# Kernel optimization log

Measured on AMD Instinct MI355X. Metric: run time of the kernel, lower is better.

The kernel has to match this reference:

```python
import jax, jax.numpy as jnp
from jax import lax

D_MODEL = 1024
BATCH = 4
SEQ = 4096
DEPTH = 2
DEC_BATCH = 16
DEC_SEQ = 16

CHUNK = 64
N_META = 16
A_HEADS = 8
A_HEAD_DIM = 64
A_WIDTH = A_HEADS * A_HEAD_DIM
A_DECAY_LORA = 64
A_AAA_LORA = 64
A_GATE_LORA = 128
A_COLS = 3 * A_WIDTH + A_DECAY_LORA + A_AAA_LORA + A_GATE_LORA
B_HEADS = 4
B_HEAD_DIM = 128
B_WIDTH = B_HEADS * B_HEAD_DIM
B_CONV = 4
B_COLS = 4 * B_WIDTH + 2 * B_HEADS
D_MIX = A_WIDTH + B_WIDTH
D_IN = A_COLS + B_COLS
D_FF = 2816
FFN_CONV = 3
RMS_EPS = 1e-6
GN_EPS = 64e-5


def rmsnorm(x, g):
    xf = x.astype(jnp.float32)
    y = xf * lax.rsqrt(jnp.mean(xf * xf, axis=-1, keepdims=True) + RMS_EPS)
    return (y * g.astype(jnp.float32)).astype(x.dtype)


def causal_dwconv(x, buf, w, b):
    K = w.shape[0]
    T = x.shape[1]
    xp = jnp.concatenate([buf.astype(x.dtype), x], axis=1)
    y = sum(w[j] * xp[:, j:j + T] for j in range(K)) + b
    return y, xp[:, T:]


def rwkv7_mix(p, shift_prev, S0, mu, w0, w2, a0, a2, g2, k_k, k_a, r_k, ln_w, ln_b):
    Bn, T, _ = p.shape
    prev = jnp.concatenate([shift_prev[:, None].astype(p.dtype), p[:, :-1]], axis=1)
    pm = (p + (prev - p) * mu).astype(jnp.float32)
    i1, i2, i3 = A_WIDTH, 2 * A_WIDTH, 3 * A_WIDTH
    i4, i5 = i3 + A_DECAY_LORA, i3 + A_DECAY_LORA + A_AAA_LORA
    r, k, v = pm[..., :i1], pm[..., i1:i2], pm[..., i2:i3]
    wl, al, gl = pm[..., i3:i4], pm[..., i4:i5], pm[..., i5:]
    w = -jax.nn.softplus(-(w0 + jnp.tanh(wl) @ w2)) - 0.5
    decay = jnp.exp(-jnp.exp(w))
    a = jax.nn.sigmoid(a0 + al @ a2)
    g = jax.nn.sigmoid(gl) @ g2
    hd = lambda t: t.reshape(Bn, T, A_HEADS, A_HEAD_DIM)
    r, k, v, decay, a = hd(r), hd(k), hd(v), hd(decay), hd(a)
    kk = k * k_k.reshape(A_HEADS, A_HEAD_DIM)
    kk = kk * lax.rsqrt(jnp.sum(kk * kk, axis=-1, keepdims=True) + 1e-12)
    k = k * (1.0 + (a - 1.0) * k_a.reshape(A_HEADS, A_HEAD_DIM))

    def step(S, inp):
        r_t, k_t, v_t, w_t, kk_t, a_t = inp
        sa = jnp.einsum('bhvk,bhk->bhv', S, -kk_t)
        S = (S * w_t[:, :, None, :] + sa[..., None] * (kk_t * a_t)[:, :, None, :]
             + v_t[..., None] * k_t[:, :, None, :])
        return S, jnp.einsum('bhvk,bhk->bhv', S, r_t)

    xs = tuple(jnp.moveaxis(t, 1, 0) for t in (r, k, v, decay, kk, a))
    S_new, y = lax.scan(step, S0.astype(jnp.float32), xs)
    y = jnp.moveaxis(y, 0, 1)
    mean = jnp.mean(y, axis=-1, keepdims=True)
    var = jnp.mean(jnp.square(y - mean), axis=-1, keepdims=True)
    y = ((y - mean) * lax.rsqrt(var + GN_EPS)).reshape(Bn, T, A_WIDTH) * ln_w + ln_b
    bonus = jnp.sum(r * k * r_k.reshape(A_HEADS, A_HEAD_DIM), axis=-1, keepdims=True) * v
    y = (y + bonus.reshape(Bn, T, A_WIDTH)) * g
    return y, p[:, -1], S_new


def mlstm_block(state, blk):
    C, n, m = state
    q, k, v, li, lf = blk
    L = q.shape[2]
    b = jnp.cumsum(lf, axis=-1)
    causal = jnp.tril(jnp.ones((L, L), dtype=bool))
    Dm = jnp.where(causal, b[..., :, None] - b[..., None, :] + li[..., None, :], -jnp.inf)
    inter = b + m[..., None]
    mt = jnp.maximum(inter, jnp.max(Dm, axis=-1))
    wi = jnp.exp(Dm - mt[..., None])
    wo = jnp.exp(inter - mt)
    s = jnp.einsum('bhtd,bhjd->bhtj', q, k) * wi
    num = wo[..., None] * jnp.einsum('bhtd,bhde->bhte', q, C) + jnp.einsum('bhtj,bhje->bhte', s, v)
    den = wo * jnp.einsum('bhtd,bhd->bht', q, n) + jnp.sum(s, axis=-1)
    h = num / jnp.maximum(jnp.abs(den), jnp.exp(-mt))[..., None]
    m_new = mt[..., -1]
    ws = jnp.exp(b[..., -1:] - b + li - m_new[..., None])
    dec = jnp.exp(b[..., -1] + m - m_new)
    C_new = dec[..., None, None] * C + jnp.einsum('bhj,bhjd,bhje->bhde', ws, k, v)
    n_new = dec[..., None] * n + jnp.einsum('bhj,bhjd->bhd', ws, k)
    return (C_new, n_new, m_new), h


def mlstm_seq(state, q, k, v, li, lf, lead):
    Bn, H, T, d = q.shape
    state, h0 = mlstm_block(state, (q[:, :, :lead], k[:, :, :lead], v[:, :, :lead], li[:, :, :lead], lf[:, :, :lead]))
    rest = T - lead
    if rest == 0:
        return state, h0
    nb = rest // CHUNK

    def blocks(t):
        t = t[:, :, lead:]
        t = t.reshape(t.shape[:2] + (nb, CHUNK) + t.shape[3:])
        return jnp.moveaxis(t, 2, 0)

    state, hs = lax.scan(mlstm_block, state, (blocks(q), blocks(k), blocks(v), blocks(li), blocks(lf)))
    hs = jnp.moveaxis(hs, 0, 2).reshape(Bn, H, rest, d)
    return state, jnp.concatenate([h0, hs], axis=2)


def mlstm_mix(p, conv_buf, C0, n0, m0, conv_w, conv_b, i_bias, f_bias, hn_w, lead):
    Bn, T, _ = p.shape
    qk, conv_new = causal_dwconv(p[..., :2 * B_WIDTH], conv_buf, conv_w, conv_b)
    qk = jax.nn.silu(qk.astype(jnp.float32))
    pf = p.astype(jnp.float32)
    v = pf[..., 2 * B_WIDTH:3 * B_WIDTH]
    o = pf[..., 3 * B_WIDTH:4 * B_WIDTH]
    gates = pf[..., 4 * B_WIDTH:]
    li = gates[..., :B_HEADS] + i_bias
    lf = jax.nn.log_sigmoid(gates[..., B_HEADS:] + f_bias)
    hd = lambda t: jnp.moveaxis(t.reshape(Bn, T, B_HEADS, B_HEAD_DIM), 2, 1)
    q = hd(qk[..., :B_WIDTH])
    k = hd(qk[..., B_WIDTH:]) * (B_HEAD_DIM ** -0.5)
    v = hd(v)
    li, lf = jnp.moveaxis(li, 2, 1), jnp.moveaxis(lf, 2, 1)
    (C, n, m), h = mlstm_seq((C0.astype(jnp.float32), n0.astype(jnp.float32), m0.astype(jnp.float32)),
                             q, k, v, li, lf, lead)
    h = jnp.moveaxis(h, 1, 2)
    h = h * lax.rsqrt(jnp.mean(h * h, axis=-1, keepdims=True) + RMS_EPS)
    h = h.reshape(Bn, T, B_WIDTH) * hn_w * jax.nn.sigmoid(o)
    return h, conv_new, C, n, m


def layer(x, st, w, lead):
    shift0, S0, bconv0, C0, n0, m0, fconv0 = st
    (norm_mix, w_in, a_mu, a_w0, a_w2, a_a0, a_a2, a_g2, a_k_k, a_k_a, a_r_k, a_ln_w, a_ln_b,
     b_conv_w, b_conv_b, b_i_bias, b_f_bias, b_hn_w, w_out, norm_ffn, w_up, ffn_conv_w, ffn_conv_b, w_down) = w
    h = rmsnorm(x, norm_mix)
    p = h @ w_in
    ya, shift1, S1 = rwkv7_mix(p[..., :A_COLS], shift0, S0, a_mu, a_w0, a_w2, a_a0, a_a2, a_g2,
                               a_k_k, a_k_a, a_r_k, a_ln_w, a_ln_b)
    yb, bconv1, C1, n1, m1 = mlstm_mix(p[..., A_COLS:], bconv0, C0, n0, m0, b_conv_w, b_conv_b,
                                       b_i_bias, b_f_bias, b_hn_w, lead)
    x = x + jnp.concatenate([ya, yb], axis=-1).astype(x.dtype) @ w_out
    h2 = rmsnorm(x, norm_ffn)
    ug = h2 @ w_up
    u, fconv1 = causal_dwconv(ug[..., :D_FF], fconv0, ffn_conv_w, ffn_conv_b)
    x = x + (jax.nn.silu(u) * ug[..., D_FF:]) @ w_down
    return x, (shift1, S1, bconv1, C1, n1, m1, fconv1)


def zero_states(b, dtype):
    f32 = jnp.float32
    return (jnp.zeros((b, A_COLS), dtype), jnp.zeros((b, A_HEADS, A_HEAD_DIM, A_HEAD_DIM), f32),
            jnp.zeros((b, B_CONV - 1, 2 * B_WIDTH), dtype), jnp.zeros((b, B_HEADS, B_HEAD_DIM, B_HEAD_DIM), f32),
            jnp.zeros((b, B_HEADS, B_HEAD_DIM), f32), jnp.zeros((b, B_HEADS), f32),
            jnp.zeros((b, FFN_CONV - 1, D_FF), dtype))


def trunk(x, states, layer_weights, lead):
    outs = []
    for l in range(DEPTH):
        st = zero_states(x.shape[0], x.dtype) if states is None else tuple(s[l] for s in states)
        x, new_st = layer(x, st, tuple(t[l] for t in layer_weights), lead)
        outs.append(new_st)
    return x, tuple(jnp.stack([o[i] for o in outs]) for i in range(7))


def setup_inputs(seed: int = 0) -> dict:
    key = jax.random.key(seed)
    ks = iter(jax.random.split(key, 40))
    nrm = lambda shape, s=1.0: s * jax.random.normal(next(ks), shape, jnp.float32)
    uni = lambda shape, lo, hi: jax.random.uniform(next(ks), shape, jnp.float32, lo, hi)
    L = DEPTH
    return {
        "x_prompt": nrm((BATCH, SEQ, D_MODEL)),
        "x_sample": nrm((DEC_BATCH, DEC_SEQ, D_MODEL)),
        "state_rwkv_shift": nrm((L, DEC_BATCH, A_COLS)),
        "state_rwkv_wkv": nrm((L, DEC_BATCH, A_HEADS, A_HEAD_DIM, A_HEAD_DIM), 0.3),
        "state_mlstm_conv": nrm((L, DEC_BATCH, B_CONV - 1, 2 * B_WIDTH)),
        "state_mlstm_C": nrm((L, DEC_BATCH, B_HEADS, B_HEAD_DIM, B_HEAD_DIM), 0.1),
        "state_mlstm_n": nrm((L, DEC_BATCH, B_HEADS, B_HEAD_DIM), 0.3),
        "state_mlstm_m": nrm((L, DEC_BATCH, B_HEADS), 1.0),
        "state_ffn_conv": nrm((L, DEC_BATCH, FFN_CONV - 1, D_FF)),
        "meta_tokens": nrm((N_META, D_MODEL)),
        "norm_mix": 1.0 + nrm((L, D_MODEL), 0.02),
        "w_in": nrm((L, D_MODEL, D_IN), D_MODEL ** -0.5),
        "a_mu": uni((L, A_COLS), 0.0, 1.0),
        "a_w0": uni((L, A_WIDTH), -6.0, -1.0),
        "a_w2": nrm((L, A_DECAY_LORA, A_WIDTH), 0.1),
        "a_a0": nrm((L, A_WIDTH), 0.5),
        "a_a2": nrm((L, A_AAA_LORA, A_WIDTH), A_AAA_LORA ** -0.5),
        "a_g2": nrm((L, A_GATE_LORA, A_WIDTH), A_GATE_LORA ** -0.5),
        "a_k_k": 0.85 + nrm((L, A_WIDTH), 0.05),
        "a_k_a": 1.0 + nrm((L, A_WIDTH), 0.05),
        "a_r_k": nrm((L, A_WIDTH), 0.1),
        "a_ln_w": 1.0 + nrm((L, A_WIDTH), 0.02),
        "a_ln_b": nrm((L, A_WIDTH), 0.02),
        "b_conv_w": nrm((L, B_CONV, 2 * B_WIDTH), B_CONV ** -0.5),
        "b_conv_b": nrm((L, 2 * B_WIDTH), 0.02),
        "b_i_bias": nrm((L, B_HEADS), 0.1),
        "b_f_bias": 3.0 + nrm((L, B_HEADS), 0.5),
        "b_hn_w": 1.0 + nrm((L, B_WIDTH), 0.02),
        "w_out": nrm((L, D_MIX, D_MODEL), D_MIX ** -0.5),
        "norm_ffn": 1.0 + nrm((L, D_MODEL), 0.02),
        "w_up": nrm((L, D_MODEL, 2 * D_FF), D_MODEL ** -0.5),
        "ffn_conv_w": nrm((L, FFN_CONV, D_FF), FFN_CONV ** -0.5),
        "ffn_conv_b": nrm((L, D_FF), 0.02),
        "w_down": nrm((L, D_FF, D_MODEL), D_FF ** -0.5),
        "norm_final": 1.0 + nrm((D_MODEL,), 0.02),
    }


def reference(x_prompt, x_sample, state_rwkv_shift, state_rwkv_wkv, state_mlstm_conv, state_mlstm_C,
              state_mlstm_n, state_mlstm_m, state_ffn_conv, meta_tokens, norm_mix, w_in, a_mu, a_w0, a_w2,
# ... rest of the reference not shown
```

## Files before the change

### kernel.hip

```cpp
#define PROBE_SYNC 0
#define PROBE_MIXA 0
#define PROBE_MIXC 0
#define PROBE_GEMM 0
#define PROBE_ML 0
#define PROBE_PRO 0
#define PROBE_OUT 0
#define PROBE_DOWN 0
#define PROBE_FIX 0
#define PROBE_P1 0
#define PROBE_P3 0
#define PROBE_SCAN 0
#include <hip/hip_runtime.h>
#include <hip/hip_cooperative_groups.h>
#include <cstdio>
#include <cstdint>
namespace cg = cooperative_groups;

#define LAS __attribute__((address_space(3)))
#define GAS __attribute__((address_space(1)))
typedef unsigned short bf16_t;
typedef short bf16x8 __attribute__((ext_vector_type(8)));
typedef float f32x4 __attribute__((ext_vector_type(4)));
typedef unsigned u32x4 __attribute__((ext_vector_type(4)));
typedef unsigned u32x2 __attribute__((ext_vector_type(2)));
// ... 547 lines not shown
  if (chunk == 0) return (const GAS bf16_t*)(p.ws + WS_ZROW);
  return P + (size_t)(chunk == 1 ? (R_META + 16 * seq + 15) : (rw_row(seq, chunk, 0) - 1)) * PLD;
}
__device__ __forceinline__ GAS bf16_t* rw_trec(GAS unsigned char* ws, int l, int item) {
  const int lo = 1 - l;
  if (item < 1408) return (GAS bf16_t*)(ws + WS_WUP + (size_t)lo * 2 * DFF * DM * 2) + (size_t)item * 4096;
  if (item < 2112) return (GAS bf16_t*)(ws + WS_WDN + (size_t)lo * DM * DFF * 2) + (size_t)(item - 1408) * 4096;
  return (GAS bf16_t*)(ws + WS_WOUT + (size_t)lo * DM * DM * 2) + (size_t)(item - 2112) * 4096;
}
static_assert(DEPTH == 2 && RW_NITEMS == 2208, "T record placement");
constexpr int RW_LC = 62;
constexpr int RW_NLITE = 1984;
static_assert((size_t)MPAD * DM * 2 + (size_t)RW_NLITE * 16384 <= (size_t)NB * SEQ * DM * 4, "Qh / Yhat records fit behind MIX in d_out");
__device__ __forceinline__ GAS bf16_t* rw_qrec(const Ctx p, int l, int seq, int h, int chunk) {
  if (seq < NB && chunk < RW_LC) return (GAS bf16_t*)p.out + (size_t)MPAD * DM + (size_t)((seq * 8 + h) * RW_LC + chunk) * 8192;
  const int hidx = seq < NB ? (seq * 8 + h) * 3 + (chunk - RW_LC) : NB * 8 * 3 + (seq - NB) * 8 + h;
  return (GAS bf16_t*)(p.ws + WS_WUP + (size_t)(1 - l) * 2 * DFF * DM * 2) + (size_t)hidx * 8192;
}
struct RwPref { u32x4 lc[4], lp[4], rc[3], rp[3]; };
template <int LIST>
__device__ __forceinline__ void rw_item_ids(int h, int k, int& seq, int& chunk, int& item) {
  if (LIST == 0) {
    if (k < NB * 65) { seq = k / 65; chunk = k - seq * 65; } else { seq = NB + (k - NB * 65); chunk = 0; }
  } else if (LIST == 1) {
    if (k < NB * 3) { seq = k / 3; chunk = RW_LC + (k - seq * 3); } else { seq = NB + (k - NB * 3); chunk = 0; }
  } else { seq = k / RW_LC; chunk = k - seq * RW_LC; }
  item = seq < NB ? (seq * 8 + h) * 65 + chunk : RW_NPROMPT + (seq - NB) * 8 + h;
}
template <int MODE, int LIST>
__device__ __forceinline__ void rw_prefetch(const Ctx p, int l, int h, int k, int tid, RwPref& pf) {
  int seq, chunk, item; rw_item_ids<LIST>(h, k, seq, chunk, item);
  const int ntok = (chunk == 0) ? 16 : 64;
  const GAS bf16_t* P = (const GAS bf16_t*)(p.ws + WS_BIG);
  const u32x4 z = (u32x4){0u, 0u, 0u, 0u};
  const int grp = MODE == 1 ? (tid & 31) : (tid & 15), colL = 1536 + 8 * grp;
#pragma unroll
  for (int u = 0; u < (MODE == 1 ? 4 : 2); ++u) {
    const int t = MODE == 1 ? ((tid >> 5) + 16 * u) : ((tid >> 4) + 32 * u);
    if (t < ntok) { pf.lc[u] = *(const u32x4*)(P + (size_t)rw_row(seq, chunk, t) * PLD + colL); pf.lp[u] = *(const u32x4*)(rw_prev_row(p, l, seq, chunk, t) + colL); }
    else { pf.lc[u] = z; pf.lp[u] = z; }
  }
  const int t2 = tid >> 3, hc0 = h * 64 + 8 * (tid & 7);
  if (t2 < ntok) {
    const GAS bf16_t* rb = P + (size_t)rw_row(seq, chunk, t2) * PLD; const GAS bf16_t* pb = rw_prev_row(p, l, seq, chunk, t2);
#pragma unroll
    for (int part = 0; part < 3; ++part) { pf.rc[part] = *(const u32x4*)(rb + part * 512 + hc0); pf.rp[part] = *(const u32x4*)(pb + part * 512 + hc0); }
  } else {
#pragma unroll
    for (int part = 0; part < 3; ++part) { pf.rc[part] = z; pf.rp[part] = z; }
  }
}
__device__ __forceinline__ void unpack8(const u32x4 w, float* o) { o[0] = bflo(w.x); o[1] = bfhi(w.x); o[2] = bflo(w.y); o[3] = bfhi(w.y); o[4] = bflo(w.z); o[5] = bfhi(w.z); o[6] = bflo(w.w); o[7] = bfhi(w.w); }

constexpr int L_PRM = L_RWEND;
static_assert(L_PRM + 640 * 4 <= 163824, "rwkv params LDS");

template <int MODE>
__device__ __forceinline__ void rwkv_phase(const Ctx p, int l, LAS unsigned char* lds, int rep) {
  const int tid0 = opaque_tid(p.wv);
  const int h = p.bid & 7, slot = p.bid >> 3, nslot = p.nblk >> 3;
  constexpr int LIST = MODE;
  constexpr int NK = MODE == 0 ? NB * 65 + SBN : NB * 3 + SBN;
  LAS bf16_t* A_row = (LAS bf16_t*)(lds + L_R1);            LAS bf16_t* B_row = A_row + 64 * LDB;  LAS bf16_t* K_row = B_row + 64 * LDB;  LAS bf16_t* R_row = K_row + 64 * LDB;
  LAS bf16_t* AT = R_row + 64 * LDB;  LAS bf16_t* VT = AT + 64 * LDB;  LAS bf16_t* BCT = VT + 64 * LDB;  LAS bf16_t* KCT = BCT + 64 * LDB;
  LAS bf16_t* WT = A_row; LAS bf16_t* X1T = B_row; LAS bf16_t* UT = K_row;
  LAS bf16_t* XW = (LAS bf16_t*)(lds + L_R2); LAS bf16_t* XA = XW + 64 * LDB; LAS bf16_t* XG = XA + 64 * LDB;
  LAS bf16_t* Aak = (LAS bf16_t*)(lds + L_R2); LAS bf16_t* Arb = Aak + 64 * LDB; LAS bf16_t* Ark = Arb + 64 * LDB; LAS bf16_t* Tb = Ark + 64 * LDB;
  LAS float* F0 = (LAS float*)(lds + L_R3); LAS float* F1 = F0 + 64 * LDF;
  LAS float* Tf = (LAS float*)(lds + L_R3); LAS float* Zf = Tf + 64 * LDT;
  LAS bf16_t* Gb = (LAS bf16_t*)(lds + L_R4);
  LAS float* segsum = (LAS float*)(lds + L_R5); LAS float* cumC = segsum + 512; LAS float* bonS = cumC + 64;
  LAS float* prm = (LAS float*)(lds + L_PRM);
  constexpr int LDG = 136;
  const GAS bf16_t* P = (const GAS bf16_t*)(p.ws + WS_BIG);

  if (tid0 < 192) prm[tid0] = p.in[12][(size_t)l * ACOLS + (tid0 >> 6) * 512 + h * 64 + (tid0 & 63)];
  else if (tid0 < 256) {
    const int c = tid0 - 192, hc = l * AW + h * 64 + c;
    prm[192 + c] = p.in[13][hc]; prm[256 + c] = p.in[15][hc]; prm[320 + c] = p.in[18][hc]; prm[384 + c] = p.in[19][hc]; prm[448 + c] = p.in[20][hc];
    prm[512 + c] = p.in[21][hc]; prm[576 + c] = p.in[22][hc];
  }
  float muL[8];
  { const GAS float* mu = p.in[12] + (size_t)l * ACOLS + 1536 + 8 * (MODE == 1 ? (tid0 & 31) : (tid0 & 15));
#pragma unroll
    for (int i = 0; i < 8; ++i) muL[i] = mu[i]; }
  const GAS bf16_t* w2T = (const GAS bf16_t*)(p.ws + WS_LORA) + ((size_t)l * AH + h) * 16384;
  const GAS bf16_t* a2T = w2T + 4096; const GAS bf16_t* g2T = w2T + 8192;

  const bool bal = (MODE == 0) && (nslot == 32);
  int xk = -1;
  if (bal && slot < 26 && (p.bid % 13) >= 9) { int rank = 0; for (int s2 = 0; s2 < slot; ++s2) rank += ((h + 8 * s2) % 13) >= 9 ? 1 : 0; if (rank < 8) xk = 256 + rank; }
  const int nmine = bal ? (slot < 26 ? (xk >= 0 ? 9 : 8) : 10) : (MODE == 1 ? (NK - (nslot - 1 - slot) + nslot - 1) / nslot : (NK - slot + nslot - 1) / nslot);
#define RW_KTH(j) (MODE == 1 ? (nslot - 1 - slot) + (j) * nslot : bal ? ((j) < 8 ? (j) * 32 + slot : (slot < 26 ? xk : 264 + ((j) - 8) * 6 + (slot - 26))) : (slot + (j) * nslot))
  const int lane_h = tid0 & 63, fr = lane_h & 15, fq = lane_h >> 4, jt0_ = ((tid0 >> 6) & 1) * 2;
    bf16x8 fw[2][2], fa[2][2], fg[2][4];
#pragma unroll
    for (int jj = 0; jj < 2; ++jj) {
#pragma unroll
      for (int s = 0; s < 2; ++s) { fw[jj][s] = *(const bf16x8*)(w2T + (16 * (jt0_ + jj) + fr) * 64 + 32 * s + 8 * fq); fa[jj][s] = *(const bf16x8*)(a2T + (16 * (jt0_ + jj) + fr) * 64 + 32 * s + 8 * fq); }
      if (MODE == 1) {
#pragma unroll
        for (int s = 0; s < 4; ++s) fg[jj][s] = *(const bf16x8*)(g2T + (16 * (jt0_ + jj) + fr) * 128 + 32 * s + 8 * fq);
      }
    }
  RwPref pf;
  int jj = 0;
  if (jj < nmine * rep) rw_prefetch<MODE, LIST>(p, l, h, RW_KTH(jj % nmine), tid0, pf);
  __syncthreads();
#pragma unroll 1
  for (; jj < nmine * rep; ++jj) {
    const int k = RW_KTH(jj % nmine);
    int tid = tid0; asm volatile("" : "+v"(tid));
    const int lane = tid & 63, wave = tid >> 6, fr = lane & 15, fq = lane >> 4, t = tid >> 3, cg = tid & 7, c0 = 8 * cg, hc0 = h * 64 + c0;
    int seq, chunk, item; rw_item_ids<LIST>(h, k, seq, chunk, item);
    const bool samp = seq >= NB; const int sb = seq - NB;
    const int ntok = (chunk == 0) ? 16 : 64;
    const int it_ = wave >> 1, jt0_ = (wave & 1) * 2;
    const bool sto = (MODE == 0);
// ... 54 lines not shown
      const f32x4 dw0 = *(const LAS f32x4*)(F0 + t * LDF + c0), dw1 = *(const LAS f32x4*)(F0 + t * LDF + c0 + 4);
      const f32x4 da0 = *(const LAS f32x4*)(F1 + t * LDF + c0), da1 = *(const LAS f32x4*)(F1 + t * LDF + c0 + 4);
      float nrm = 0.f, bon = 0.f, av[8];
#pragma unroll
      for (int i = 0; i < 8; ++i) {
        const float dwv = i < 4 ? dw0[i & 3] : dw1[i & 3], dav = i < 4 ? da0[i & 3] : da1[i & 3];
        const float wl = -softplusf_(-(prm[192 + c0 + i] + dwv)) - 0.5f;
        lw[i] = valid ? -__expf(wl) : 0.f;
        av[i] = sigmoidf_(prm[256 + c0 + i] + dav);
        nk[i] = kraw[i] * prm[320 + c0 + i];
        nrm += nk[i] * nk[i];
        k2[i] = kraw[i] * (1.f + (av[i] - 1.f) * prm[384 + c0 + i]);
        bon += rr[i] * k2[i] * prm[448 + c0 + i];
      }
      nrm += __shfl_xor(nrm, 1); nrm += __shfl_xor(nrm, 2); nrm += __shfl_xor(nrm, 4);
      bon += __shfl_xor(bon, 1); bon += __shfl_xor(bon, 2); bon += __shfl_xor(bon, 4);
      const float rn = rsqrtf(nrm + 1e-12f);
#pragma unroll
      for (int i = 0; i < 8; ++i) { nk[i] *= rn; kb[i] = nk[i] * av[i]; }
      if (MODE == 1 && cg == 0) bonS[t] = bon;
      if (MODE == 0 && cg == 0) ((GAS float*)(p.ws + WS_BONUS))[(size_t)item * 64 + t] = bon;
      *(LAS f32x4*)(F0 + t * LDF + c0) = (f32x4){lw[0], lw[1], lw[2], lw[3]};
      *(LAS f32x4*)(F0 + t * LDF + c0 + 4) = (f32x4){lw[4], lw[5], lw[6], lw[7]};
    }
    __syncthreads();
    {
      const int c = tid & 63, seg = tid >> 6;
      float s = 0.f;
#pragma unroll
      for (int i = 0; i < 8; ++i) { s += F0[(8 * seg + i) * LDF + c]; F0[(8 * seg + i) * LDF + c] = s; }
      segsum[seg * 64 + c] = s;
      __syncthreads();
      float off = 0.f;
      for (int s2 = 0; s2 < seg; ++s2) off += segsum[s2 * 64 + c];
#pragma unroll
      for (int i = 0; i < 8; ++i) F0[(8 * seg + i) * LDF + c] += off;
      if (seg == 7) cumC[c] = s + off;
    }
    __syncthreads();
    {
      const f32x4 cu0 = *(const LAS f32x4*)(F0 + t * LDF + c0), cu1 = *(const LAS f32x4*)(F0 + t * LDF + c0 + 4);
      float oa[8], ob[8], ok[8], orr[8], obc[8], okc[8];
#pragma unroll
      for (int i = 0; i < 8; ++i) {
        const float cu = i < 4 ? cu0[i & 3] : cu1[i & 3], cc = cumC[c0 + i];
        const float ec = __expf(cu), em1 = __expf(cu - lw[i]), ei = __expf(-cu), eC = __expf(cc - cu);
        oa[i] = -nk[i] * em1; ob[i] = kb[i] * ei; ok[i] = k2[i] * ei; orr[i] = rr[i] * ec; obc[i] = kb[i] * eC; okc[i] = k2[i] * eC;
      }
      u32x4 w;
      w.x = pk2(oa[0], oa[1]); w.y = pk2(oa[2], oa[3]); w.z = pk2(oa[4], oa[5]); w.w = pk2(oa[6], oa[7]); *(LAS u32x4*)(A_row + t * LDB + c0) = w;
      w.x = pk2(ob[0], ob[1]); w.y = pk2(ob[2], ob[3]); w.z = pk2(ob[4], ob[5]); w.w = pk2(ob[6], ob[7]); *(LAS u32x4*)(B_row + t * LDB + c0) = w;
      w.x = pk2(ok[0], ok[1]); w.y = pk2(ok[2], ok[3]); w.z = pk2(ok[4], ok[5]); w.w = pk2(ok[6], ok[7]); *(LAS u32x4*)(K_row + t * LDB + c0) = w;
      if (MODE == 1 || sto) { w.x = pk2(orr[0], orr[1]); w.y = pk2(orr[2], orr[3]); w.z = pk2(orr[4], orr[5]); w.w = pk2(orr[6], orr[7]); *(LAS u32x4*)(R_row + t * LDB + c0) = w; }
#pragma unroll
      for (int i = 0; i < 8; ++i) {
        const int so = (c0 + i) * LDB + (((t >> 3) ^ cg) << 3) + (t & 7);
        AT[so] = (bf16_t)f2bf(oa[i]); VT[so] = (bf16_t)f2bf(vv[i]);
        BCT[so] = (bf16_t)f2bf(obc[i]); KCT[so] = (bf16_t)f2bf(okc[i]);
      }
    }
    if (jj + 1 < nmine * rep) { int tidp = tid; asm volatile("" : "+v"(tidp)); rw_prefetch<MODE, LIST>(p, l, h, RW_KTH((jj + 1) % nmine), tidp, pf); }
    GAS bf16_t* MTg = (GAS bf16_t*)(p.ws + WS_AUX) + (size_t)item * 8192;
    u32x4 trec = (u32x4){0u, 0u, 0u, 0u};
    if (MODE == 1) trec = *(const GAS u32x4*)(rw_trec(p.ws, l, item) + t * 64 + c0);
    GAS bf16_t* Ng = MTg + 4096;
    __syncthreads();
    {
      const int it = wave >> 1, jt0 = (wave & 1) * 2;
#pragma unroll
      for (int jj = 0; jj < 2; ++jj) {
        const int jt = jt0 + jj, i = 16 * it + fr, j0 = 16 * jt + 4 * fq;
        f32x4 z = (f32x4){0.f, 0.f, 0.f, 0.f};
        f32x4 ab = z, ak = z;
        if (jt <= it) {
          if (MODE == 0) ab = mma_nt<64>(A_row + 16 * it * LDB, LDB, B_row + 16 * jt * LDB, LDB, lane, ab);
          ak = mma_nt<64>(A_row + 16 * it * LDB, LDB, K_row + 16 * jt * LDB, LDB, lane, ak);
        }
#pragma unroll
        for (int u = 0; u < 4; ++u) { if (j0 + u >= i) { ab[u] = 0.f; ak[u] = 0.f; } if (MODE == 0) Tf[i * LDT + j0 + u] = ab[u]; }
        *(LAS u32x2*)(Aak + i * LDB + j0) = pack4(ak);
        if (MODE == 1 || sto) {
          f32x4 rb = z, rk = z;
          if (jt <= it) {
            rb = mma_nt<64>(R_row + 16 * it * LDB, LDB, B_row + 16 * jt * LDB, LDB, lane, rb);
            rk = mma_nt<64>(R_row + 16 * it * LDB, LDB, K_row + 16 * jt * LDB, LDB, lane, rk);
          }
#pragma unroll
          for (int u = 0; u < 4; ++u) if (j0 + u > i) { rb[u] = 0.f; rk[u] = 0.f; }
          *(LAS u32x2*)(Arb + i * LDB + j0) = pack4(rb);
          *(LAS u32x2*)(Ark + i * LDB + j0) = pack4(rk);
        }
      }
    }
    if (MODE == 1) *(LAS u32x4*)(Tb + t * LDB + c0) = trec;
    __syncthreads();
    if (MODE == 0) {
    if (tid < 64) {
      const int b = tid >> 4, j = tid & 15; const LAS float* Ab = Tf + (16 * b) * LDT + 16 * b;
      float x[16];
#pragma unroll
      for (int i = 0; i < 16; ++i) {
        float s = (i == j) ? 1.f : 0.f;
#pragma unroll
        for (int m = 0; m < i; ++m) s += Ab[i * LDT + m] * x[m];
        x[i] = (i < j) ? 0.f : s;
      }
#pragma unroll
      for (int i = 0; i < 16; ++i) Tf[(16 * b + i) * LDT + 16 * b + j] = x[i];
    }
    __syncthreads();
    if (wave < 2) {
      const int r0 = 32 * wave + 16, cb = 32 * wave, lm = lane & 15, lk = lane >> 4;
// ... 6 lines not shown
      f32x4 o = (f32x4){0.f, 0.f, 0.f, 0.f};
#pragma unroll
      for (int ks = 0; ks < 4; ++ks) o = __builtin_amdgcn_mfma_f32_16x16x4f32(Tf[(r0 + lm) * LDT + r0 + 4 * ks + lk], Zf[(r0 + 4 * ks + lk) * LDT + cb + lm], o, 0, 0, 0);
#pragma unroll
      for (int r = 0; r < 4; ++r) Tf[(r0 + 4 * lk + r) * LDT + cb + lm] = o[r];
    }
    __syncthreads();
    if (wave < 4) {
      const int ti = wave >> 1, tj = wave & 1, lm = lane & 15, lk = lane >> 4;
      f32x4 z = (f32x4){0.f, 0.f, 0.f, 0.f};
#pragma unroll
      for (int ks = 0; ks < 8; ++ks) z = __builtin_amdgcn_mfma_f32_16x16x4f32(Tf[(32 + 16 * ti + lm) * LDT + 4 * ks + lk], Tf[(4 * ks + lk) * LDT + 16 * tj + lm], z, 0, 0, 0);
#pragma unroll
      for (int r = 0; r < 4; ++r) Zf[(32 + 16 * ti + 4 * lk + r) * LDT + 16 * tj + lm] = z[r];
    } else {
      const int w4 = tid - 256;
#pragma unroll
      for (int q = 0; q < 2; ++q) {
        const int idx = w4 + 256 * q;
        if (idx < 384) {
          const int row = idx < 256 ? (idx >> 3) : 32 + ((idx - 256) >> 2), ch = idx < 256 ? (idx & 7) : 4 + ((idx - 256) & 3);
          float o[8];
#pragma unroll
          for (int i = 0; i < 8; ++i) o[i] = Tf[row * LDT + 8 * ch + i];
          u32x4 w; w.x = pk2(o[0], o[1]); w.y = pk2(o[2], o[3]); w.z = pk2(o[4], o[5]); w.w = pk2(o[6], o[7]);
          *(LAS u32x4*)(Tb + row * LDB + 8 * ch) = w;
        }
      }
    }
    __syncthreads();
    if (wave < 4) {
      const int ti = wave >> 1, tj = wave & 1, lm = lane & 15, lk = lane >> 4;
      f32x4 o = (f32x4){0.f, 0.f, 0.f, 0.f};
#pragma unroll
      for (int ks = 0; ks < 8; ++ks) o = __builtin_amdgcn_mfma_f32_16x16x4f32(Tf[(32 + 16 * ti + lm) * LDT + 32 + 4 * ks + lk], Zf[(32 + 4 * ks + lk) * LDT + 16 * tj + lm], o, 0, 0, 0);
#pragma unroll
      for (int r = 0; r < 4; ++r) Tb[(32 + 16 * ti + 4 * lk + r) * LDB + 16 * tj + lm] = (bf16_t)f2bf(o[r]);
    }
    __syncthreads();
    }
    bf16x8 s0f[4][2];
    if (MODE == 1 && wave < 4) {
#pragma unroll
      for (int jt = 0; jt < 4; ++jt)
#pragma unroll
        for (int s = 0; s < 2; ++s) s0f[jt][s] = *(const bf16x8*)(Ng + (16 * jt + fr) * 64 + 32 * s + 8 * fq);
    }
    {
      const int it = wave >> 1, jt0 = (wave & 1) * 2;
#pragma unroll
      for (int jj = 0; jj < 2; ++jj) {
        const int jt = jt0 + jj, i = 16 * it + fr, j0 = 16 * jt + 4 * fq;
        f32x4 z = (f32x4){0.f, 0.f, 0.f, 0.f};
        const f32x4 wt = mma_sw<64, true, false>(AT + 16 * it * LDB, LDB, it, Tb + 16 * jt * LDB, LDB, jt, lane, z);
        const f32x4 x1 = mma_sw<64, true, false>(VT + 16 * it * LDB, LDB, it, Aak + 16 * jt * LDB, LDB, jt, lane, z);
        *(LAS u32x2*)(WT + i * LDB + j0) = pack4(wt);
        *(LAS u32x2*)(X1T + i * LDB + j0) = pack4(x1);
      }
    }
    __syncthreads();
    {
      const int it = wave >> 1, jt0 = (wave & 1) * 2;
#pragma unroll
      for (int jj = 0; jj < 2; ++jj) {
        const int jt = jt0 + jj, i = 16 * it + fr, j0 = 16 * jt + 4 * fq;
        const f32x4 ut = mma_nt<64>(X1T + 16 * it * LDB, LDB, Tb + 16 * jt * LDB, LDB, lane, (f32x4){0.f, 0.f, 0.f, 0.f});
        *(LAS u32x2*)(UT + i * LDB + j0) = pack4(ut);
      }
    }
    __syncthreads();
    if (MODE == 0) {
      const int it = wave >> 1, jt0 = (wave & 1) * 2;
      u32x2 recp[4][2];
#pragma unroll
      for (int a_ = 0; a_ < 4; ++a_) { recp[a_][0] = (u32x2){0u, 0u}; recp[a_][1] = (u32x2){0u, 0u}; }
#pragma unroll
      for (int jj = 0; jj < 2; ++jj) {
        const int jt = jt0 + jj, i = 16 * it + fr, j0 = 16 * jt + 4 * fq;
        f32x4 z = (f32x4){0.f, 0.f, 0.f, 0.f};
        f32x4 mt = mma_sw<64, true, false>(BCT + 16 * it * LDB, LDB, it, WT + 16 * jt * LDB, LDB, jt, lane, z);
#pragma unroll
        for (int u = 0; u < 4; ++u) if (j0 + u == i) mt[u] += __expf(cumC[i]);
        recp[0][jj] = pack4(mt);
        f32x4 nn = mma_sw<64, false, true>(UT + 16 * it * LDB, LDB, it, BCT + 16 * jt * LDB, LDB, jt, lane, z);
        nn = mma_sw<64, true, true>(VT + 16 * it * LDB, LDB, it, KCT + 16 * jt * LDB, LDB, jt, lane, nn);
        recp[1][jj] = pack4(nn);
        if (sto) {
          f32x4 qh = mma_nt<64>(Arb + 16 * it * LDB, LDB, WT + 16 * jt * LDB, LDB, lane, z);
          const u32x2 rv = *(const LAS u32x2*)(R_row + i * LDB + j0);
          qh[0] += bflo(rv.x); qh[1] += bfhi(rv.x); qh[2] += bflo(rv.y); qh[3] += bfhi(rv.y);
          recp[2][jj] = pack4(qh);
          f32x4 yh = mma_nt<64>(Arb + 16 * it * LDB, LDB, UT + 16 * jt * LDB, LDB, lane, z);
          yh = mma_sw<64, false, true>(Ark + 16 * it * LDB, LDB, it, VT + 16 * jt * LDB, LDB, jt, lane, yh);
          recp[3][jj] = pack4(yh);
        }
      }
      {
        const int ro = (16 * it + fr) * 64 + 32 * (jt0 >> 1) + 8 * fq;
        GAS bf16_t* Qg = rw_qrec(p, l, seq, h, chunk);
        u32x4 w;
        w.x = recp[0][0].x; w.y = recp[0][0].y; w.z = recp[0][1].x; w.w = recp[0][1].y; *(GAS u32x4*)(MTg + ro) = w;
        w.x = recp[1][0].x; w.y = recp[1][0].y; w.z = recp[1][1].x; w.w = recp[1][1].y; *(GAS u32x4*)(Ng + ro) = w;
        if (sto) {
          w.x = recp[2][0].x; w.y = recp[2][0].y; w.z = recp[2][1].x; w.w = recp[2][1].y; *(GAS u32x4*)(Qg + ro) = w;
          w.x = recp[3][0].x; w.y = recp[3][0].y; w.z = recp[3][1].x; w.w = recp[3][1].y; *(GAS u32x4*)(Qg + 4096 + ro) = w;
        }
      }
      const bool lastc = samp ? true : (chunk == 64);
      if (h == 0 && lastc) {
        const int lastrow = samp ? (R_SAMP + 16 * sb + 15) : (SEQ * seq + SEQ - 1);
        GAS float* sh = p.out + (samp ? O_SSHIFT : O_PSHIFT) + ((size_t)l * (samp ? SBN : NB) + (samp ? sb : seq)) * ACOLS;
        for (int e = tid; e < ACOLS; e += 512) sh[e] = bf2f(P[(size_t)lastrow * PLD + e]);
      }
    } else {
      {
        const int it = wave >> 1, jt0 = (wave & 1) * 2;
#pragma unroll
        for (int jj = 0; jj < 2; ++jj) {
          const int jt = jt0 + jj, i = 16 * it + fr, j0 = 16 * jt + 4 * fq;
          f32x4 qh = mma_nt<64>(Arb + 16 * it * LDB, LDB, WT + 16 * jt * LDB, LDB, lane, (f32x4){0.f, 0.f, 0.f, 0.f});
          const u32x2 rv = *(const LAS u32x2*)(R_row + i * LDB + j0);
          qh[0] += bflo(rv.x); qh[1] += bfhi(rv.x); qh[2] += bflo(rv.y); qh[3] += bfhi(rv.y);
          *(LAS u32x2*)(R_row + i * LDB + j0) = pack4(qh);
        }
      }
      __syncthreads();
      LAS float* OUTf = F0;
      if (wave < 4) {
        const int it = wave, i = 16 * it + fr;
        f32x4 y[4];
        float s1 = 0.f, s2 = 0.f;
#pragma unroll
        for (int jt = 0; jt < 4; ++jt) {
          f32x4 a = (f32x4){0.f, 0.f, 0.f, 0.f};
#pragma unroll
          for (int s = 0; s < 2; ++s) a = __builtin_amdgcn_mfma_f32_16x16x32_bf16(s0f[jt][s], ldfrag(R_row + (16 * it + fr) * LDB + 32 * s + 8 * fq), a, 0, 0, 0);
          a = mma_nt<64>(Arb + 16 * it * LDB, LDB, UT + 16 * jt * LDB, LDB, lane, a);
          a = mma_sw<64, false, true>(Ark + 16 * it * LDB, LDB, it, VT + 16 * jt * LDB, LDB, jt, lane, a);
          y[jt] = a;
          s1 += a[0] + a[1] + a[2] + a[3];
        }
        s1 += __shfl_xor(s1, 16); s1 += __shfl_xor(s1, 32);
        const float mean = s1 * (1.f / 64.f);
#pragma unroll
        for (int jt = 0; jt < 4; ++jt) { y[jt] = y[jt] - mean; s2 += y[jt][0] * y[jt][0] + y[jt][1] * y[jt][1] + y[jt][2] * y[jt][2] + y[jt][3] * y[jt][3]; }
        s2 += __shfl_xor(s2, 16); s2 += __shfl_xor(s2, 32);
// ... 479 lines not shown
        float s = 0.f;
#pragma unroll
        for (int u = 0; u < 2; ++u) {
          float qv[8]; unpack8(*(const LAS u32x4*)(Qs + t * ML_QP + d0 + 8 * u), qv);
          { const f32x4 n0 = *(const LAS f32x4*)(nvec + d0 + 8 * u), n1 = *(const LAS f32x4*)(nvec + d0 + 8 * u + 4);
            s += qv[0] * n0[0] + qv[1] * n0[1] + qv[2] * n0[2] + qv[3] * n0[3] + qv[4] * n1[0] + qv[5] * n1[1] + qv[6] * n1[2] + qv[7] * n1[3]; }
        }
        s += __shfl_xor(s, 1); s += __shfl_xor(s, 2); s += __shfl_xor(s, 4);
        if ((tid & 7) == 0) qn[t] = s;
      }
      __syncthreads();
      {
        bf16x8 cf[4];
#pragma unroll
        for (int s = 0; s < 4; ++s) { const u32x2 lo = pack4(C[2 * s]), hi = pack4(C[2 * s + 1]); u32x4 w; w.x = lo.x; w.y = lo.y; w.z = hi.x; w.w = hi.y; cf[s] = __builtin_bit_cast(bf16x8, w); }
        float p2[4][4];
#pragma unroll
        for (int it = 0; it < 4; ++it) {
          f32x4 acc = (f32x4){0.f, 0.f, 0.f, 0.f};
#pragma unroll
          for (int s = 0; s < 4; ++s) acc = __builtin_amdgcn_mfma_f32_16x16x32_bf16(ldfrag(Qs + (16 * it + fr) * ML_QP + 32 * s + 8 * fq), cf[s], acc, 0, 0, 0);
          const f32x4 w4 = *(const LAS f32x4*)(wo + 16 * it + 4 * fq);
          acc = acc * w4;
#pragma unroll
          for (int s = 0; s < 2; ++s) acc = __builtin_amdgcn_mfma_f32_16x16x32_bf16(ldfrag(Sb + (16 * it + fr) * LDB + 32 * s + 8 * fq), ldfrag(VT + (16 * wave + fr) * ML_TP + 8 * ((4 * s + fq) ^ ((2 * wave + (fr >> 3)) & 7))), acc, 0, 0, 0);
#pragma unroll
          for (int r = 0; r < 4; ++r) {
            const int t = 16 * it + 4 * fq + r;
            const float den = wo[t] * qn[t] + rsum[t * 4] + rsum[t * 4 + 1];
            const float hv = acc[r] * __builtin_amdgcn_rcpf(fmaxf(fabsf(den), emt[t]));
            Hf[t * ML_HP + 16 * wave + fr] = hv;
            float sq = hv * hv;
            sq += __shfl_xor(sq, 1); sq += __shfl_xor(sq, 2); sq += __shfl_xor(sq, 4); sq += __shfl_xor(sq, 8);
            p2[it][r] = sq;
          }
        }
        if (fr == 0) {
#pragma unroll
          for (int it = 0; it < 4; ++it)
#pragma unroll
            for (int r = 0; r < 4; ++r) part[(16 * it + 4 * fq + r) * 8 + wave] = p2[it][r];
        }
      }
    }
    {
#pragma unroll
      for (int i = 0; i < 8; ++i) {
        f32x4 acc = C[i] * dec;
#pragma unroll
        for (int s = 0; s < 2; ++s) acc = __builtin_amdgcn_mfma_f32_16x16x32_bf16(ldfrag(KT + (16 * i + fr) * ML_TP + 8 * ((4 * s + fq) ^ ((2 * i + (fr >> 3)) & 7))), ldfrag(VS + (16 * wave + fr) * ML_TP + 8 * ((4 * s + fq) ^ ((2 * wave + (fr >> 3)) & 7))), acc, 0, 0, 0);
        C[i] = acc;
      }
    }
    {
      f32x4 acc = (f32x4){0.f, 0.f, 0.f, 0.f};
#pragma unroll
      for (int s2 = 0; s2 < 2; ++s2) {
        bf16x8 wb;
        { const f32x4 a0 = *(const LAS f32x4*)(wsv + 32 * s2 + 8 * fq), a1 = *(const LAS f32x4*)(wsv + 32 * s2 + 8 * fq + 4);
          u32x4 w; w.x = pk2(a0[0], a0[1]); w.y = pk2(a0[2], a0[3]); w.z = pk2(a1[0], a1[1]); w.w = pk2(a1[2], a1[3]);
          if (fr != 0) w = (u32x4){0u, 0u, 0u, 0u};
          wb = __builtin_bit_cast(bf16x8, w); }
        acc = __builtin_amdgcn_mfma_f32_16x16x32_bf16(ldfrag(KT + (16 * wave + fr) * ML_TP + 8 * ((4 * s2 + fq) ^ ((2 * wave + (fr >> 3)) & 7))), wb, acc, 0, 0, 0);
      }
      if (fr == 0) {
        LAS float* np = nvec + 32 * (wave >> 1) + 8 * fq + 4 * (wave & 1);
        const f32x4 old = *(const LAS f32x4*)np;
        *(LAS f32x4*)np = old * dec + acc;
      }
    }
    __syncthreads();
    if (MODE == 1) {
      const int t = tid >> 3, e0 = (tid & 7) * 16;
      if (t < ntok) {
        float ps = 0.f;
#pragma unroll
        for (int w = 0; w < 8; ++w) ps += part[t * 8 + w];
        const float rs = rsqrtf(ps * (1.f / 128.f) + RMS_EPS);
        const size_t row = (size_t)ml_row(seq, tau0 + t);
        float og[16]; unpack8(og0, og); unpack8(og1, og + 8);
        float o[16];
#pragma unroll
        for (int i = 0; i < 16; ++i) o[i] = Hf[t * ML_HP + e0 + i] * rs * cwl[1280 + e0 + i] * sigmoidf_(og[i]);
        u32x4 w; w.x = pk2(o[0], o[1]); w.y = pk2(o[2], o[3]); w.z = pk2(o[4], o[5]); w.w = pk2(o[6], o[7]);
        GAS bf16_t* mx = (GAS bf16_t*)p.out + row * DM + 512 + hd * 128 + e0;
        *(u32x4*)mx = w;
        w.x = pk2(o[8], o[9]); w.y = pk2(o[10], o[11]); w.z = pk2(o[12], o[13]); w.w = pk2(o[14], o[15]);
        *(u32x4*)(mx + 8) = w;
      }
    }
    m = mnew;
  }
  {
    const int tid = tid0, lane = tid & 63, wave = tid >> 6, fr = lane & 15, fq = lane >> 4;
    if (MODE == 0) {
      GAS unsigned char* rec = agg + ((size_t)((seq * BH + hd) * (ML_NG - 1) + grp)) * AGG_BYTES;
#pragma unroll
      for (int ip = 0; ip < 4; ++ip) { const u32x2 a = pack4(C[2 * ip]), b = pack4(C[2 * ip + 1]); u32x4 w; w.x = a.x; w.y = a.y; w.z = b.x; w.w = b.y; *(GAS u32x4*)((GAS bf16_t*)rec + (size_t)((wave * 4 + ip) * 64 + lane) * 8) = w; }
      if (tid < 128) ((GAS float*)(rec + 32768))[tid] = nvec[ml_pos(tid)];
      if (tid == 0) { ((GAS float*)(rec + 32768 + 512))[0] = asum; ((GAS float*)(rec + 32768 + 512))[1] = m; }
    } else if (samp || grp == ML_NG - 1) {
      const int nb_ = samp ? SBN : NB, bi = samp ? sb : seq;
      GAS float* co = p.out + (samp ? O_SC : O_PC) + (((size_t)l * nb_ + bi) * BH + hd) * 128 * 128;
#pragma unroll
      for (int i = 0; i < 8; ++i)
#pragma unroll
        for (int r = 0; r < 4; ++r) co[(size_t)(16 * i + 4 * fq + r) * 128 + 16 * wave + fr] = C[i][r];
      if (tid < 128) p.out[(samp ? O_SN : O_PN) + (((size_t)l * nb_ + bi) * BH + hd) * 128 + tid] = nvec[ml_pos(tid)];
      if (tid == 0) p.out[(samp ? O_SM : O_PM) + ((size_t)l * nb_ + bi) * BH + hd] = m;
      if (tid < 256) {
        const int cwi = (tid >> 7) * 512 + hd * 128 + (tid & 127);
        GAS float* cvo = p.out + (samp ? O_SCONV : O_PCONV) + ((size_t)l * nb_ + bi) * 3 * 1024;
        const int last = samp ? 15 : (TP - 1);
#pragma unroll
        for (int j = 0; j < 3; ++j) cvo[j * 1024 + cwi] = bf2f(P[(size_t)ml_row(seq, last - 2 + j) * PLD + MB + cwi]);
      }
    }
  }
  __syncthreads();
}


__device__ __forceinline__ void gates_pass(const Ctx p, int l, unsigned* flag, unsigned need) {
  const int tid = opaque_tid(p.wv), lane = tid & 63, wave = tid >> 6, fr = lane & 15, fq = lane >> 4;
  const int blk = p.bid * 8 + wave;
  if (blk >= R_TOT / 16) return;
  if (blk >= R_SAMP / 16 && need) {
    unsigned sp = 0;
    while ((unsigned)__builtin_amdgcn_readfirstlane(__hip_atomic_load(flag, __ATOMIC_RELAXED, __HIP_MEMORY_SCOPE_AGENT)) < need) { __builtin_amdgcn_s_sleep(2); if (++sp > (1u << 22)) break; }
    __builtin_amdgcn_fence(__ATOMIC_ACQUIRE, "agent");
  }
  const GAS bf16_t* X = (const GAS bf16_t*)(p.ws + WS_XB0) + (size_t)(16 * blk + fr) * DM + 8 * fq;
  const GAS bf16_t* W = (const GAS bf16_t*)(p.ws + WS_WIN) + ((size_t)l * NINP + 3840 + fr) * DM + 8 * fq;
  f32x4 acc = (f32x4){0.f, 0.f, 0.f, 0.f};
#pragma unroll 8
  for (int s = 0; s < DM / 32; ++s) acc = __builtin_amdgcn_mfma_f32_16x16x32_bf16(*(const GAS bf16x8*)(W + 32 * s), *(const GAS bf16x8*)(X + 32 * s), acc, 0, 0, 0);
  if (fq < 2) {
    const int row = 16 * blk + fr;
    const float rs = row_rstd((const GAS float*)(p.ws + WS_SS) + (size_t)(2 * l) * MPAD * 4, row);
    *(GAS u32x2*)((GAS bf16_t*)(p.ws + WS_BIG) + (size_t)row * PLD + 3840 + 4 * fq) = pack4(acc * rs);
  }
}


// ... 264 lines not shown
```

Measured before the change: 1.663 ms.

## Use LDS transpose reads instead of storing transposed RWKV operand copies

The RWKV state pass stops scattering element-wise transposed copies of the A, V, BC and KC operands into LDS. It now writes them token-major with vectorized stores and reads them transposed for MFMA through ds_read_tr16_b64. This removes many scalar LDS stores. The mLSTM loop also moves a barrier to sit before the n-vector update and adds one at the end of each iteration, which changes sync placement. A static_assert restricts rwkv_phase to MODE 0, so this relies on MODE 1 being handled by a separate lite path.

Result: no change. 1.657 ms (-0.4%).

```diff
diff --git a/kernel.hip b/kernel.hip
--- a/kernel.hip
+++ b/kernel.hip
@@ -623,6 +623,26 @@
 }
 __device__ __forceinline__ void unpack8(const u32x4 w, float* o) { o[0] = bflo(w.x); o[1] = bfhi(w.x); o[2] = bflo(w.y); o[3] = bfhi(w.y); o[4] = bflo(w.z); o[5] = bfhi(w.z); o[6] = bflo(w.w); o[7] = bfhi(w.w); }
 
+typedef short s16x4_t __attribute__((ext_vector_type(4)));
+__device__ __forceinline__ bf16x8 ldfrag_tr(const LAS bf16_t* ARR, int ct, int s, int lane) {
+  const int g = lane >> 4, i = lane & 15;
+  const LAS bf16_t* p = ARR + (32 * s + 8 * g + (i >> 2)) * LDB + 16 * ct + 4 * (i & 3);
+  const s16x4_t lo = __builtin_amdgcn_ds_read_tr16_b64_v4i16((LAS s16x4_t*)p), hi = __builtin_amdgcn_ds_read_tr16_b64_v4i16((LAS s16x4_t*)(p + 4 * LDB));
+  u32x4 w; w.x = __builtin_bit_cast(u32x2, lo).x; w.y = __builtin_bit_cast(u32x2, lo).y; w.z = __builtin_bit_cast(u32x2, hi).x; w.w = __builtin_bit_cast(u32x2, hi).y;
+  return __builtin_bit_cast(bf16x8, w);
+}
+template <bool TX, bool TY>
+__device__ __forceinline__ f32x4 mma_tt(const LAS bf16_t* X, int xt, const LAS bf16_t* Y, int yt, int lane, f32x4 acc) {
+  const int r = lane & 15, q = lane >> 4;
+#pragma unroll
+  for (int s = 0; s < 2; ++s) {
+    const bf16x8 xb = TX ? ldfrag_tr(X, xt, s, lane) : ldfrag(X + (16 * xt + r) * LDB + 32 * s + 8 * q);
+    const bf16x8 ya = TY ? ldfrag_tr(Y, yt, s, lane) : ldfrag(Y + (16 * yt + r) * LDB + 32 * s + 8 * q);
+    acc = __builtin_amdgcn_mfma_f32_16x16x32_bf16(ya, xb, acc, 0, 0, 0);
+  }
+  return acc;
+}
+
 constexpr int L_PRM = L_RWEND;
 static_assert(L_PRM + 640 * 4 <= 163824, "rwkv params LDS");
 
@@ -634,7 +654,9 @@
   constexpr int NK = MODE == 0 ? NB * 65 + SBN : NB * 3 + SBN;
   LAS bf16_t* A_row = (LAS bf16_t*)(lds + L_R1);            LAS bf16_t* B_row = A_row + 64 * LDB;  LAS bf16_t* K_row = B_row + 64 * LDB;  LAS bf16_t* R_row = K_row + 64 * LDB;
   LAS bf16_t* AT = R_row + 64 * LDB;  LAS bf16_t* VT = AT + 64 * LDB;  LAS bf16_t* BCT = VT + 64 * LDB;  LAS bf16_t* KCT = BCT + 64 * LDB;
-  LAS bf16_t* WT = A_row; LAS bf16_t* X1T = B_row; LAS bf16_t* UT = K_row;
+  static_assert(MODE == 0, "only the state pass is kept up to date (token-major operand arrays + transposed reads); the output side is rwkv_phase_lite");
+  LAS bf16_t* WT = AT; LAS bf16_t* X1T = B_row; LAS bf16_t* UT = K_row;
+  LAS bf16_t* V_row = VT; LAS bf16_t* BC_row = BCT; LAS bf16_t* KC_row = KCT;
   LAS bf16_t* XW = (LAS bf16_t*)(lds + L_R2); LAS bf16_t* XA = XW + 64 * LDB; LAS bf16_t* XG = XA + 64 * LDB;
   LAS bf16_t* Aak = (LAS bf16_t*)(lds + L_R2); LAS bf16_t* Arb = Aak + 64 * LDB; LAS bf16_t* Ark = Arb + 64 * LDB; LAS bf16_t* Tb = Ark + 64 * LDB;
   LAS float* F0 = (LAS float*)(lds + L_R3); LAS float* F1 = F0 + 64 * LDF;
@@ -795,12 +817,9 @@
       w.x = pk2(ob[0], ob[1]); w.y = pk2(ob[2], ob[3]); w.z = pk2(ob[4], ob[5]); w.w = pk2(ob[6], ob[7]); *(LAS u32x4*)(B_row + t * LDB + c0) = w;
       w.x = pk2(ok[0], ok[1]); w.y = pk2(ok[2], ok[3]); w.z = pk2(ok[4], ok[5]); w.w = pk2(ok[6], ok[7]); *(LAS u32x4*)(K_row + t * LDB + c0) = w;
       if (MODE == 1 || sto) { w.x = pk2(orr[0], orr[1]); w.y = pk2(orr[2], orr[3]); w.z = pk2(orr[4], orr[5]); w.w = pk2(orr[6], orr[7]); *(LAS u32x4*)(R_row + t * LDB + c0) = w; }
-#pragma unroll
-      for (int i = 0; i < 8; ++i) {
-        const int so = (c0 + i) * LDB + (((t >> 3) ^ cg) << 3) + (t & 7);
-        AT[so] = (bf16_t)f2bf(oa[i]); VT[so] = (bf16_t)f2bf(vv[i]);
-        BCT[so] = (bf16_t)f2bf(obc[i]); KCT[so] = (bf16_t)f2bf(okc[i]);
-      }
+      w.x = pk2(vv[0], vv[1]); w.y = pk2(vv[2], vv[3]); w.z = pk2(vv[4], vv[5]); w.w = pk2(vv[6], vv[7]); *(LAS u32x4*)(V_row + t * LDB + c0) = w;
+      w.x = pk2(obc[0], obc[1]); w.y = pk2(obc[2], obc[3]); w.z = pk2(obc[4], obc[5]); w.w = pk2(obc[6], obc[7]); *(LAS u32x4*)(BC_row + t * LDB + c0) = w;
+      w.x = pk2(okc[0], okc[1]); w.y = pk2(okc[2], okc[3]); w.z = pk2(okc[4], okc[5]); w.w = pk2(okc[6], okc[7]); *(LAS u32x4*)(KC_row + t * LDB + c0) = w;
     }
     if (jj + 1 < nmine * rep) { int tidp = tid; asm volatile("" : "+v"(tidp)); rw_prefetch<MODE, LIST>(p, l, h, RW_KTH((jj + 1) % nmine), tidp, pf); }
     GAS bf16_t* MTg = (GAS bf16_t*)(p.ws + WS_AUX) + (size_t)item * 8192;
@@ -913,8 +932,8 @@
       for (int jj = 0; jj < 2; ++jj) {
         const int jt = jt0 + jj, i = 16 * it + fr, j0 = 16 * jt + 4 * fq;
         f32x4 z = (f32x4){0.f, 0.f, 0.f, 0.f};
-        const f32x4 wt = mma_sw<64, true, false>(AT + 16 * it * LDB, LDB, it, Tb + 16 * jt * LDB, LDB, jt, lane, z);
-        const f32x4 x1 = mma_sw<64, true, false>(VT + 16 * it * LDB, LDB, it, Aak + 16 * jt * LDB, LDB, jt, lane, z);
+        const f32x4 wt = mma_tt<true, false>(A_row, it, Tb, jt, lane, z);
+        const f32x4 x1 = mma_tt<true, false>(V_row, it, Aak, jt, lane, z);
         *(LAS u32x2*)(WT + i * LDB + j0) = pack4(wt);
         *(LAS u32x2*)(X1T + i * LDB + j0) = pack4(x1);
       }
@@ -939,12 +958,12 @@
       for (int jj = 0; jj < 2; ++jj) {
         const int jt = jt0 + jj, i = 16 * it + fr, j0 = 16 * jt + 4 * fq;
         f32x4 z = (f32x4){0.f, 0.f, 0.f, 0.f};
-        f32x4 mt = mma_sw<64, true, false>(BCT + 16 * it * LDB, LDB, it, WT + 16 * jt * LDB, LDB, jt, lane, z);
+        f32x4 mt = mma_tt<true, false>(BC_row, it, WT, jt, lane, z);
 #pragma unroll
         for (int u = 0; u < 4; ++u) if (j0 + u == i) mt[u] += __expf(cumC[i]);
         recp[0][jj] = pack4(mt);
-        f32x4 nn = mma_sw<64, false, true>(UT + 16 * it * LDB, LDB, it, BCT + 16 * jt * LDB, LDB, jt, lane, z);
-        nn = mma_sw<64, true, true>(VT + 16 * it * LDB, LDB, it, KCT + 16 * jt * LDB, LDB, jt, lane, nn);
+        f32x4 nn = mma_tt<false, true>(UT, it, BC_row, jt, lane, z);
+        nn = mma_tt<true, true>(V_row, it, KC_row, jt, lane, nn);
         recp[1][jj] = pack4(nn);
         if (sto) {
           f32x4 qh = mma_nt<64>(Arb + 16 * it * LDB, LDB, WT + 16 * jt * LDB, LDB, lane, z);
@@ -952,7 +971,7 @@
           qh[0] += bflo(rv.x); qh[1] += bfhi(rv.x); qh[2] += bflo(rv.y); qh[3] += bfhi(rv.y);
           recp[2][jj] = pack4(qh);
           f32x4 yh = mma_nt<64>(Arb + 16 * it * LDB, LDB, UT + 16 * jt * LDB, LDB, lane, z);
-          yh = mma_sw<64, false, true>(Ark + 16 * it * LDB, LDB, it, VT + 16 * jt * LDB, LDB, jt, lane, yh);
+          yh = mma_tt<false, true>(Ark, it, V_row, jt, lane, yh);
           recp[3][jj] = pack4(yh);
         }
       }
@@ -1538,6 +1557,7 @@
         C[i] = acc;
       }
     }
+    __syncthreads();
     {
       f32x4 acc = (f32x4){0.f, 0.f, 0.f, 0.f};
 #pragma unroll
@@ -1555,7 +1575,6 @@
         *(LAS f32x4*)np = old * dec + acc;
       }
     }
-    __syncthreads();
     if (MODE == 1) {
       const int t = tid >> 3, e0 = (tid & 7) * 16;
       if (t < ntok) {
@@ -1576,6 +1595,7 @@
       }
     }
     m = mnew;
+    __syncthreads();
   }
   {
     const int tid = tid0, lane = tid & 63, wave = tid >> 6, fr = lane & 15, fq = lane >> 4;
```
